# Kernel tuning notes

Hardware: AMD Instinct MI355X
Metric: run time of the kernel (lower is better)

## Reference

```python
"""One inference step of a hybrid diffusion / flow-matching backbone (context-as-prefix, adaLN).

Each of the DEPTH layers runs three token mixers in parallel on the same RMS-normalised,
adaLN-modulated input, all fed by ONE combined input projection:
  A) 2-D neighbourhood attention over the latent grid (8 heads x 64) with a learned per-head
     relative-position bias; latent queries additionally attend to ALL context keys in the same softmax.
  B) multi-scale pooling mixer (4 channel groups, centred mean windows 2/4/8/16, minus token).
  C) Conformer convolution module (GLU -> depthwise conv width 31 -> LayerNorm -> swish).
Each branch is projected to D_MODEL, merged with per-channel sigmoid gates (from the input), then one
output projection; gated residual; then a SwiGLU FFN sub-layer; one final RMSNorm.
Context tokens use c_ctx for modulation and only see context tokens; latent tokens use c.

Inputs:
  x_prompt (BATCH, SEQ, D_MODEL)        context tokens of new requests (group i)
  x_sample (DEC_BATCH, DEC_SEQ, D_MODEL) noisy latent tokens (group ii), grid width GRID_W
  cache_k, cache_v (DEC_BATCH, DEPTH, PAST_LEN, NA_HEADS, NA_HEAD_DIM) cached context keys / values
  c (DEC_BATCH, D_MODEL) conditioning vectors; c_ctx (D_MODEL,) learned context conditioning
  followed by the per-layer weights (stacked over DEPTH) and final_g.
Output tuple:
  (y_prompt (BATCH, SEQ, D_MODEL),
   y_sample (DEC_BATCH, DEC_SEQ, D_MODEL),
   new_k (BATCH, DEPTH, SEQ, NA_HEADS, NA_HEAD_DIM),
   new_v (BATCH, DEPTH, SEQ, NA_HEADS, NA_HEAD_DIM))
"""
import jax, jax.numpy as jnp
from jax import lax
import numpy as np

D_MODEL = 1024
BATCH = 16
SEQ = 256
DEPTH = 4
DEC_BATCH = 2
DEC_SEQ = 1024
PAST_LEN = 256

GRID_W = 64
NA_HEADS = 8
NA_HEAD_DIM = D_MODEL // 16
NA_WIDTH = NA_HEADS * NA_HEAD_DIM
NA_KH = 8
NA_KW = 16
POOL_WINDOWS = (2, 4, 8, 16)
POOL_GROUPS = 4
POOL_WIDTH = D_MODEL // 4
POOL_GROUP_DIM = POOL_WIDTH // POOL_GROUPS
CONV_WIDTH = D_MODEL // 4
CONV_K = 31
N_BRANCH = 3
N_IN = 3 * NA_WIDTH + POOL_WIDTH + 2 * CONV_WIDTH + N_BRANCH * D_MODEL
FFN_HIDDEN = ((8 * D_MODEL + 3 * 256 - 1) // (3 * 256)) * 256
N_MOD = 6
EPS = 1e-6
NEG_INF = -1e30


def _rmsnorm(x, g):
    xf = x.astype(jnp.float32)
    y = xf * lax.rsqrt(jnp.mean(xf * xf, axis=-1, keepdims=True) + EPS)
    return (y * g.astype(jnp.float32)).astype(x.dtype)


def _layernorm(x, g, b):
    xf = x.astype(jnp.float32)
    mu = jnp.mean(xf, axis=-1, keepdims=True)
    xc = xf - mu
    y = xc * lax.rsqrt(jnp.mean(xc * xc, axis=-1, keepdims=True) + EPS)
    return (y * g.astype(jnp.float32) + b.astype(jnp.float32)).astype(x.dtype)


def _modulation(cond, w_mod, b_mod):
    m = jax.nn.silu(cond) @ w_mod + b_mod
    return jnp.split(m[:, None, :], N_MOD, axis=-1)


def _split_in(u):
    B, L, _ = u.shape
    bounds = np.cumsum([NA_WIDTH, NA_WIDTH, NA_WIDTH, POOL_WIDTH, 2 * CONV_WIDTH]).tolist()
    q, k, v, p_in, c_in, g_in = jnp.split(u, bounds, axis=-1)
    shp = (B, L, NA_HEADS, NA_HEAD_DIM)
    return q.reshape(shp), k.reshape(shp), v.reshape(shp), p_in, c_in, g_in


def _context_attention(q, k, v):
    B, L, H, dh = q.shape
    s = jnp.einsum('bqhd,bkhd->bhqk', q, k).astype(jnp.float32) * (dh ** -0.5)
    p = jax.nn.softmax(s, axis=-1).astype(v.dtype)
    return jnp.einsum('bhqk,bkhd->bqhd', p, v).reshape(B, L, H * dh)


def _neighbourhood_attention(q, k, v, k_ctx, v_ctx, rpb):
    B, L, H, dh = q.shape
    rows = L // GRID_W
    kh = min(NA_KH, rows)
    r = jnp.arange(rows)
    row_start = jnp.clip(r - kh // 2, 0, rows - kh)
    row_idx = row_start[:, None] + jnp.arange(kh)[None, :]
    c = jnp.arange(GRID_W)
    col_start = jnp.clip(c - NA_KW // 2, 0, GRID_W - NA_KW)
    col_in = (c[None, :] >= col_start[:, None]) & (c[None, :] < col_start[:, None] + NA_KW)
    qg = q.reshape(B, rows, GRID_W, H, dh)
    kg = k.reshape(B, rows, GRID_W, H, dh)[:, row_idx]
    vg = v.reshape(B, rows, GRID_W, H, dh)[:, row_idx]
    scale = dh ** -0.5
    s_loc = jnp.einsum('brqhd,brjkhd->bhrqjk', qg, kg).astype(jnp.float32) * scale
    ri = (row_idx - r[:, None]) + NA_KH - 1
    ci = jnp.clip(c[None, :] - c[:, None], -(NA_KW - 1), NA_KW - 1) + NA_KW - 1
    bias = rpb[:, ri[:, None, :, None], ci[None, :, None, :]]
    s_loc = jnp.where(col_in[None, None, None, :, None, :],
                      s_loc + bias[None].astype(jnp.float32), NEG_INF)
    s_ctx = jnp.einsum('brqhd,bchd->bhrqc', qg, k_ctx).astype(jnp.float32) * scale
    n_loc = kh * GRID_W
    s = jnp.concatenate([s_loc.reshape(B, H, rows, GRID_W, n_loc), s_ctx], axis=-1)
    p = jax.nn.softmax(s, axis=-1)
    p_loc = p[..., :n_loc].reshape(B, H, rows, GRID_W, kh, GRID_W).astype(v.dtype)
    p_ctx = p[..., n_loc:].astype(v.dtype)
    o = (jnp.einsum('bhrqjk,brjkhd->brqhd', p_loc, vg)
         + jnp.einsum('bhrqc,bchd->brqhd', p_ctx, v_ctx))
    return o.reshape(B, L, H * dh)


def _pool_mixer(p_in, w_pool, pool_scale):
    B, L, C = p_in.shape
    pf = p_in.astype(jnp.float32)
    cs = jnp.concatenate([jnp.zeros((B, 1, C), jnp.float32), lax.cumsum(pf, axis=1)], axis=1)
    t = jnp.arange(L)
    outs = []
    for g, w in enumerate(POOL_WINDOWS):
        lo = jnp.clip(t - w // 2, 0, L)
        hi = jnp.clip(t - w // 2 + w, 0, L)
        seg = cs[:, :, g * POOL_GROUP_DIM:(g + 1) * POOL_GROUP_DIM]
        cnt = (hi - lo).astype(jnp.float32)[None, :, None]
        outs.append((seg[:, hi] - seg[:, lo]) / cnt)
    pooled = (jnp.concatenate(outs, axis=-1) - pf).astype(p_in.dtype)
    y = jnp.einsum('blgc,gcd->blgd', pooled.reshape(B, L, POOL_GROUPS, POOL_GROUP_DIM), w_pool)
    return y.reshape(B, L, POOL_WIDTH) * pool_scale


def _conv_mixer(c_in, w_dw, b_dw, conv_norm_g, conv_norm_b):
    a, g = jnp.split(c_in, 2, axis=-1)
    h = a * jax.nn.sigmoid(g)
    h = lax.conv_general_dilated(h, w_dw[:, None, :], window_strides=(1,),
                                 padding=[(CONV_K // 2, CONV_K // 2)],
                                 dimension_numbers=('NWC', 'WIO', 'NWC'),
                                 feature_group_count=CONV_WIDTH) + b_dw
    h = _layernorm(h, conv_norm_g, conv_norm_b)
    return jax.nn.silu(h)


def _layer(x, mod, k_ctx, v_ctx, norm1_g, norm2_g, w_in, b_gate, rpb, w_oa, w_pool, pool_scale,
           w_ob, w_dw, b_dw, conv_norm_g, conv_norm_b, w_oc, w_out, w_gu, w_down):
    shift1, scale1, gate1, shift2, scale2, gate2 = mod
    B, L, D = x.shape
    h = _rmsnorm(x, norm1_g) * (1 + scale1) + shift1
    u = h @ w_in
    q, k, v, p_in, c_in, g_in = _split_in(u)
    if k_ctx is None:
        y_a = _context_attention(q, k, v)
        kv_out = (k, v)
    else:
        y_a = _neighbourhood_attention(q, k, v, k_ctx, v_ctx, rpb)
        kv_out = None
    y_a = y_a @ w_oa
    y_b = _pool_mixer(p_in, w_pool, pool_scale) @ w_ob
    y_c = _conv_mixer(c_in, w_dw, b_dw, conv_norm_g, conv_norm_b) @ w_oc
    gates = jax.nn.sigmoid(g_in + b_gate).reshape(B, L, N_BRANCH, D)
    merged = gates[:, :, 0] * y_a + gates[:, :, 1] * y_b + gates[:, :, 2] * y_c
    x = x + gate1 * (merged @ w_out)
    h2 = _rmsnorm(x, norm2_g) * (1 + scale2) + shift2
    a, b = jnp.split(h2 @ w_gu, 2, axis=-1)
    x = x + gate2 * ((jax.nn.silu(a) * b) @ w_down)
    return x, kv_out


def setup_inputs(seed: int = 0) -> dict:
    key = jax.random.key(seed)
    ks = jax.random.split(key, 32)

    def nrm(k, shape, scale):
        return scale * jax.random.normal(k, shape, jnp.float32)

    D = D_MODEL
    kv_shape = (DEC_BATCH, DEPTH, PAST_LEN, NA_HEADS, NA_HEAD_DIM)
    return {
        "x_prompt": nrm(ks[0], (BATCH, SEQ, D), 1.0),
        "x_sample": nrm(ks[1], (DEC_BATCH, DEC_SEQ, D), 1.0),
        "cache_k": nrm(ks[2], kv_shape, 1.0),
        "cache_v": nrm(ks[3], kv_shape, 1.0),
        "c": nrm(ks[4], (DEC_BATCH, D), 1.0),
        "c_ctx": nrm(ks[5], (D,), 1.0),
        "w_mod": nrm(ks[6], (DEPTH, D, N_MOD * D), 0.5 * D ** -0.5),
        "b_mod": nrm(ks[7], (DEPTH, N_MOD * D), 0.02),
        "norm1_g": 1.0 + nrm(ks[8], (DEPTH, D), 0.05),
        "norm2_g": 1.0 + nrm(ks[9], (DEPTH, D), 0.05),
        "w_in": nrm(ks[10], (DEPTH, D, N_IN), D ** -0.5),
        "b_gate": nrm(ks[11], (DEPTH, N_BRANCH * D), 0.02),
        "rpb": nrm(ks[12], (DEPTH, NA_HEADS, 2 * NA_KH - 1, 2 * NA_KW - 1), 0.1),
        "w_oa": nrm(ks[13], (DEPTH, NA_WIDTH, D), NA_WIDTH ** -0.5),
        "w_pool": nrm(ks[14], (DEPTH, POOL_GROUPS, POOL_GROUP_DIM, POOL_GROUP_DIM), POOL_GROUP_DIM ** -0.5),
        "pool_scale": 1.0 + nrm(ks[15], (DEPTH, POOL_WIDTH), 0.05),
        "w_ob": nrm(ks[16], (DEPTH, POOL_WIDTH, D), POOL_WIDTH ** -0.5),
        "w_dw": nrm(ks[17], (DEPTH, CONV_K, CONV_WIDTH), CONV_K ** -0.5),
        "b_dw": nrm(ks[18], (DEPTH, CONV_WIDTH), 0.02),
        "conv_norm_g": 1.0 + nrm(ks[19], (DEPTH, CONV_WIDTH), 0.05),
        "conv_norm_b": nrm(ks[20], (DEPTH, CONV_WIDTH), 0.02),
        "w_oc": nrm(ks[21], (DEPTH, CONV_WIDTH, D), CONV_WIDTH ** -0.5),
        "w_out": nrm(ks[22], (DEPTH, D, D), D ** -0.5),
        "w_gu": nrm(ks[23], (DEPTH, D, 2 * FFN_HIDDEN), D ** -0.5),
        "w_down": nrm(ks[24], (DEPTH, FFN_HIDDEN, D), FFN_HIDDEN ** -0.5),
        "final_g": 1.0 + nrm(ks[25], (D,), 0.05),
    }


def reference(x_prompt, x_sample, cache_k, cache_v, c, c_ctx, w_mod, b_mod, norm1_g, norm2_g,
              w_in, b_gate, rpb, w_oa, w_pool, pool_scale, w_ob, w_dw, b_dw, conv_norm_g,
              conv_norm_b, w_oc, w_out, w_gu, w_down, final_g):
    xp = x_prompt
    xs = x_sample
    ks_out, vs_out = [], []
    for l in range(DEPTH):
        prm = dict(norm1_g=norm1_g[l], norm2_g=norm2_g[l], w_in=w_in[l], b_gate=b_gate[l],
                   rpb=rpb[l], w_oa=w_oa[l], w_pool=w_pool[l], pool_scale=pool_scale[l],
                   w_ob=w_ob[l], w_dw=w_dw[l], b_dw=b_dw[l], conv_norm_g=conv_norm_g[l],
                   conv_norm_b=conv_norm_b[l], w_oc=w_oc[l], w_out=w_out[l], w_gu=w_gu[l],
                   w_down=w_down[l])
        mod_ctx = _modulation(c_ctx[None, :], w_mod[l], b_mod[l])
        mod_lat = _modulation(c, w_mod[l], b_mod[l])
        xp, kv = _layer(xp, mod_ctx, None, None, **prm)
        xs, _ = _layer(xs, mod_lat, cache_k[:, l], cache_v[:, l], **prm)
        ks_out.append(kv[0])
        vs_out.append(kv[1])
    y_prompt = _rmsnorm(xp, final_g)
    y_sample = _rmsnorm(xs, final_g)
    new_k = jnp.stack(ks_out, axis=1)
    new_v = jnp.stack(vs_out, axis=1)
    return (y_prompt, y_sample, new_k, new_v)
```

## Files before the change

kernel.hip:

```cpp
#include <hip/hip_runtime.h>
#include <cstdio>
#include <cstdint>

#ifndef MK_PER_PHASE
#define MK_PER_PHASE 0
#endif

#ifndef MK_REPEAT
#define MK_REPEAT 0
#endif
#define MK_REPS(bit) ((MK_REPEAT >> (bit)) & 1 ? 2 : 1)
#ifndef MK_VAR
#define MK_VAR 0
#endif

constexpr int D = 1024, MP = 4096, MS = 2048, M = MP + MS, DEPTH = 4;
constexpr int NIN = 5376, FFN = 2816, NGU = 2 * FFN, NMOD = 6 * D;
constexpr int NAW = 512, PW = 256, CW = 256, CONVK = 31;
constexpr float EPS = 1e-6f;
constexpr float LOG2E = 1.4426950408889634f;
constexpr float QSCALE = 0.125f * LOG2E;

constexpr size_t MiB = 1u << 20;
constexpr size_t WS_CTL = 0, CTL_ZERO_BYTES = 5 * MiB / 4;
// ... 48 lines not shown
__device__ __forceinline__ float wave_sum(float v) {
#pragma unroll
    for (int o = 1; o < 64; o <<= 1) v += __shfl_xor(v, o);
    return v;
}
__device__ __forceinline__ int pos_of_key(int t) { return (t & ~12) | ((t & 4) << 1) | ((t & 8) >> 1); }
__device__ __forceinline__ int mod_row_of_pm(int pm) { return pm < 16 ? 0 : 1 + ((pm - 16) >> 2); }

namespace pg8 {
constexpr int BM = 256, BK = 64, HALF = 128, HTB = HALF * BK * 2  , STAGE_BYTES = 8 * HTB, NXCD = 8, WGM = 4;
__host__ __device__ __forceinline__ int lds_byte(int r, int c) { return r * 128 + ((((c >> 3) ^ (r >> 1)) & 7) << 4) + (c & 7) * 2; }
__host__ __device__ __forceinline__ void stage_rc(int b, int& R, int& C) { R = b >> 7; C = (((b >> 4) ^ (R >> 1)) & 7) * 8; }
__host__ __device__ __forceinline__ int perm32(int rho) { const int n = rho >> 4, i = rho & 15; return 8 * (i >> 2) + 4 * n + (i & 3); }

struct Unit { int pm, pn, k0, nt, kind, half; };
struct Gemm { const bf16_t* A; const bf16_t* Bt; int lda, ldb; };

struct TileOrder {
    int nM, nN, nwg, G, c, nt;
    __device__ void init(int M_, int N_, int K_, int G_, int c_) { nM = M_ / BM; nN = N_ / BM; nwg = nM * nN; G = G_; c = c_; nt = K_ / BK; }
    __device__ bool next(int i, Unit& u) const {
        const long L = (long)i * G + c; if (L >= nwg) return false;
        int wgid = (int)L; { const int q = nwg / NXCD, r = nwg % NXCD, xcd = wgid % NXCD, off = wgid / NXCD; wgid = (xcd < r ? xcd * (q + 1) : r * (q + 1) + (xcd - r) * q) + off; }
        const int nig = WGM * nN, gid = wgid / nig, fm = gid * WGM, gsz = (nM - fm) < WGM ? (nM - fm) : WGM;
        u.pm = fm + ((wgid % nig) % gsz); u.pn = (wgid % nig) / gsz; u.k0 = 0; u.nt = nt; u.kind = 0; u.half = 0; return true;
    }
};
struct TileOrderGU {
    int nM, nN, nwg, nw, c, nt;
    __device__ void init(int M_, int N_, int K_, int nw_, int c_) { nM = M_ / BM; nN = N_ / BM; nwg = nM * nN; nw = nw_; c = c_; nt = K_ / BK; }
    __device__ __forceinline__ void done(const Unit&, int) const {}
    __device__ void tile_of(int L, Unit& u) const {
        const int wgid = (L % NXCD) * (nwg / NXCD) + L / NXCD;
        const int nig = WGM * nN, gid = wgid / nig, fm = gid * WGM, gsz = (nM - fm) < WGM ? (nM - fm) : WGM;
        u.pm = fm + ((wgid % nig) % gsz); u.pn = (wgid % nig) / gsz; u.k0 = 0; u.nt = nt; u.kind = 0;
    }
    __device__ bool next(int i, Unit& u) const {
        if (c >= nw || i > 2) return false;
        if (i < 2) { tile_of(i * nw + c, u); u.half = 0; return true; }
        const int j = c >> 3, per = (nwg - 2 * nw) / NXCD;
        if (j >= 2 * per) return false;
        tile_of(2 * nw + (j >> 1) * NXCD + (c & 7), u); u.half = 1 + (j & 1); return true;
    }
};

struct PanelOrder {
    int c, nseg, ka, na, kb, nb, kc, nc;
    __device__ bool next(int i, Unit& u) const {
        if (c >= 96 || i >= nseg) return false;
        const int T = (c & 7) * 12 + (c >> 3);
        u.pm = T >> 2; u.pn = T & 3; u.k0 = i == 0 ? ka : (i == 1 ? kb : kc); u.nt = i == 0 ? na : (i == 1 ? nb : nc); u.kind = i; u.half = 0; return true;
    }
};

template <class Epi, class Sched>
__device__ __forceinline__ void gemm_phase(LAS unsigned char* lds, const Gemm g, const Sched& S, const Epi& E) {
    int tid = threadIdx.x; asm volatile("" : "+v"(tid));
    const int wid = __builtin_amdgcn_readfirstlane(tid >> 6), lane = tid & 63, wr = wid >> 2, wc = wid & 3, fr = lane & 15, fq = lane >> 4;
    unsigned voffA[2], voffB[2];
#pragma unroll
    for (int i = 0; i < 2; ++i) { int R, C; stage_rc(tid * 16 + i * 8192, R, C); const int Rb = (R & ~31) + perm32(R & 31);
        voffA[i] = (unsigned)(R * g.lda + C) * 2u; voffB[i] = (unsigned)(Rb * g.ldb + C) * 2u; }
    const size_t kstep = (size_t)(BK * 2);
    const size_t hstepA = (size_t)HALF * g.lda * 2, hstepB = (size_t)HALF * g.ldb * 2;
    const size_t tstepA = 2 * hstepA, tstepB = 2 * hstepB;
    const unsigned ldsw = (unsigned)wid * 1024u;
    const int aoffk[2] = {lds_byte(wr * 64 + fr, fq * 8), lds_byte(wr * 64 + fr, fq * 8 + 32)}, boffk[2] = {lds_byte(wc * 32 + fr, fq * 8), lds_byte(wc * 32 + fr, fq * 8 + 32)};
#define PG8_SA(b, h) (((b) * 2 + (h)) * HTB)
// ... 576 lines not shown
        }
    }
    const f32x4 lg = *(const f32x4*)(P.cng + 4 * lane), lb = *(const f32x4*)(P.cnb + 4 * lane);
    float s1[T], s2[T];
#pragma unroll
    for (int tt = 0; tt < T; ++tt) s1[tt] = (acc[tt][0] + acc[tt][1]) + (acc[tt][2] + acc[tt][3]);
#pragma unroll
    for (int o = 1; o < 64; o <<= 1)
#pragma unroll
        for (int tt = 0; tt < T; ++tt) s1[tt] += __shfl_xor(s1[tt], o);
#pragma unroll
    for (int tt = 0; tt < T; ++tt) { const float mu = s1[tt] * (1.0f / CW); acc[tt] = acc[tt] - mu; s2[tt] = (acc[tt][0] * acc[tt][0] + acc[tt][1] * acc[tt][1]) + (acc[tt][2] * acc[tt][2] + acc[tt][3] * acc[tt][3]); }
#pragma unroll
    for (int o = 1; o < 64; o <<= 1)
#pragma unroll
        for (int tt = 0; tt < T; ++tt) s2[tt] += __shfl_xor(s2[tt], o);
#pragma unroll
    for (int tt = 0; tt < T; ++tt) {
        const float rstd = 1.0f / sqrtf(s2[tt] * (1.0f / CW) + EPS);
        f32x4 y = acc[tt] * rstd * lg + lb;
#pragma unroll
        for (int e = 0; e < 4; ++e) y[e] = y[e] * sigmoidf_(y[e]);
        u32x2 o; o.x = pk2(y[0], y[1]); o.y = pk2(y[2], y[3]);
        *(u32x2*)(P.Abr + (size_t)(row0 + tt) * D + 768 + 4 * lane) = o;
    }
}

#define XB_TMO      128
#define XB_XCNT(j)  (256  + 64 * (j))
#define XB_XSUB(j)  (1280 + 64 * (j))
#define XB_XGEN(j)  (2304 + 64 * (j))
#define XB_TOP      3328
#define XB_TOPGEN   3392
#define XCD_BAR_WORDS 3456
#define XB_SPIN_CAP (1u << 18)
__device__ __forceinline__ unsigned xb_ld(unsigned* p)              { return __hip_atomic_load(p, __ATOMIC_RELAXED, __HIP_MEMORY_SCOPE_AGENT); }
__device__ __forceinline__ unsigned xb_add(unsigned* p, unsigned v) { return __hip_atomic_fetch_add(p, v, __ATOMIC_RELAXED, __HIP_MEMORY_SCOPE_AGENT); }
__device__ __forceinline__ unsigned xb_xcc_id() { return (unsigned)__builtin_amdgcn_s_getreg((3 << 11) | 20) & 0xFu; }
#define XB_SPIN(cond, bar) do { unsigned _sp = 0; while (cond) { __builtin_amdgcn_s_sleep(1); \
    if ((++_sp & 255u) == 0u) { if (xb_ld(&(bar)[XB_TMO])) break; if (_sp > XB_SPIN_CAP) { atomicAdd(&(bar)[XB_TMO], 1u); break; } } } } while (0)
struct XcdBarrier { unsigned* bar; unsigned x; unsigned nloc, nx; };
__device__ __forceinline__ XcdBarrier xcd_barrier_post(unsigned* bar) {
    XcdBarrier b; b.bar = bar; b.x = xb_xcc_id(); b.nloc = 0u; b.nx = 0u;
    if (threadIdx.x == 0) (void)xb_add(&bar[XB_XCNT(b.x)], 1u);
    return b;
}
__device__ __forceinline__ void xcd_barrier_complete(unsigned* bar, unsigned x, unsigned& nloc, unsigned& nx) {
    const unsigned G = gridDim.x * gridDim.y * gridDim.z;
    unsigned sum, cnt, mine, sp = 0u;
    for (;;) {
        sum = 0u; cnt = 0u; mine = 0u;
#pragma unroll
        for (unsigned j = 0; j < 16; ++j) { const unsigned c = xb_ld(&bar[XB_XCNT(j)]); sum += c; cnt += (c > 0u) ? 1u : 0u; mine = (j == x) ? c : mine; }
        if (sum == G) break;
        __builtin_amdgcn_s_sleep(1);
        if ((++sp & 255u) == 0u) { if (xb_ld(&bar[XB_TMO])) break; if (sp > XB_SPIN_CAP) { atomicAdd(&bar[XB_TMO], 1u); break; } }
    }
    nloc = mine > 0u ? mine : 1u; nx = cnt > 0u ? cnt : 1u;
}
__device__ __forceinline__ void xcd_barrier(XcdBarrier& b) {
    asm volatile("s_waitcnt vmcnt(0)" ::: "memory");
    __syncthreads();
    if (threadIdx.x == 0) {
        unsigned* bar = b.bar;
        __builtin_amdgcn_s_waitcnt(0);
        unsigned nloc = b.nloc, nx = b.nx;
        if (nloc == 0u) { xcd_barrier_complete(bar, b.x, nloc, nx); b.nloc = nloc; b.nx = nx; }
        const unsigned old = xb_add(&bar[XB_XSUB(b.x)], 1u);
        const unsigned gen = old / nloc;
        if (old + 1u == (gen + 1u) * nloc) {
            __builtin_amdgcn_fence(__ATOMIC_RELEASE, "agent");
            asm volatile("s_waitcnt vmcnt(0)" ::: "memory");
            const unsigned og = xb_add(&bar[XB_TOP], 1u);
            const unsigned tg = og / nx;
            if (og + 1u == (tg + 1u) * nx) xb_add(&bar[XB_TOPGEN], 1u);
            else XB_SPIN(xb_ld(&bar[XB_TOPGEN]) == tg, bar);
            __builtin_amdgcn_fence(__ATOMIC_ACQUIRE, "agent");
            xb_add(&bar[XB_XGEN(b.x)], 1u);
            asm volatile("s_waitcnt vmcnt(0)" ::: "memory");
        } else {
            XB_SPIN(xb_ld(&bar[XB_XGEN(b.x)]) == gen, bar);
            __builtin_amdgcn_fence(__ATOMIC_ACQUIRE, "agent");
            asm volatile("s_waitcnt vmcnt(0)" ::: "memory");
        }
    }
    __syncthreads();
}

constexpr int TP_PITCH = 65, TP_BYTES = 64 * TP_PITCH * 4;
template <bool WITH_C, bool GU_PERM>
__device__ __forceinline__ void transpose_item(const float* W, int N, bf16_t* WT, int ldt, int kcol0, LAS float* scr, int item, int lane,
                                               const float* shraw  , const float* shb  , float* csum  ) {
    const int nblk = N / 64, kb = item / nblk, nb = item % nblk, k0 = 64 * kb, n0 = 64 * nb;
    {
        const int r4 = lane >> 4, c4 = lane & 15;
        f32x4 v[16];
#pragma unroll
        for (int i = 0; i < 16; ++i) v[i] = __builtin_nontemporal_load((const f32x4*)(W + (size_t)(k0 + 4 * i + r4) * N + n0 + 4 * c4));
#pragma unroll
        for (int i = 0; i < 16; ++i) { LAS float* p = scr + (4 * i + r4) * TP_PITCH + 4 * c4; p[0] = v[i][0]; p[1] = v[i][1]; p[2] = v[i][2]; p[3] = v[i][3]; }
    }
    const int c = lane & 7, nn = lane >> 3;
    f32x4 sh[3][2];
    if (WITH_C) {
#pragma unroll
        for (int r = 0; r < 3; ++r)
#pragma unroll
            for (int h = 0; h < 2; ++h) sh[r][h] = *(const f32x4*)(shraw + (size_t)r * NMOD + k0 + 8 * c + 4 * h) + *(const f32x4*)(shb + k0 + 8 * c + 4 * h);
    }
    LDS_WAIT(); asm volatile("" ::: "memory");
#pragma unroll
    for (int j = 0; j < 8; ++j) {
        const int n = 8 * j + nn; const LAS float* s = scr + (8 * c) * TP_PITCH + n;
        float w[8];
#pragma unroll
        for (int q = 0; q < 8; ++q) w[q] = s[q * TP_PITCH];
        u32x4 o; o.x = pk2(w[0], w[1]); o.y = pk2(w[2], w[3]); o.z = pk2(w[4], w[5]); o.w = pk2(w[6], w[7]);
        int nrow = n0 + n;
// ... 17 lines not shown
#ifndef MK_TAIL
#define MK_TAIL I_LAYER
#endif
constexpr int I_TAIL = MK_TAIL, I_HEAD = I_LAYER - I_TAIL;
constexpr int I_MIX = (I_TAIL >= 512) ? 512 : 0;
#ifndef MK_BG1
#define MK_BG1 1536
#endif
constexpr int I_BG1 = MK_BG1;
static_assert(I_HEAD + I_BG1 <= I_LAYER - I_MIX, "background split");
#define TRANSPOSE_LAYER_ITEM(l_, r0_, scr_, lane_) do { const int tl_ = (l_); int tr_ = (r0_); \
        const float* shraw1_ = MODRAW + (size_t)(tl_ * 3) * NMOD; const float* shraw2_ = MODRAW + (size_t)(tl_ * 3) * NMOD + 3 * D; \
        if (tr_ < I_IN) { transpose_item<true, false>(w_in + (size_t)tl_ * D * NIN, NIN, WIN + (size_t)tl_ * NIN * D, D, 0, scr_, tr_, lane_, shraw1_, b_mod + (size_t)tl_ * NMOD, C1 + (size_t)(tl_ * 3) * NIN); break; } tr_ -= I_IN; \
        if (tr_ < I_GU) { transpose_item<true, true>(w_gu + (size_t)tl_ * D * NGU, NGU, WGU + (size_t)tl_ * NGU * D, D, 0, scr_, tr_, lane_, shraw2_, b_mod + (size_t)tl_ * NMOD + 3 * D, C2 + (size_t)(tl_ * 3) * NGU); break; } tr_ -= I_GU; \
        if (tr_ < I_DN) { transpose_item<false, false>(w_down + (size_t)tl_ * FFN * D, D, WDN + (size_t)tl_ * D * FFN, FFN, 0, scr_, tr_, lane_, nullptr, nullptr, nullptr); break; } tr_ -= I_DN; \
        if (tr_ < I_OUT) { transpose_item<false, false>(w_out + (size_t)tl_ * D * D, D, WOUT + (size_t)tl_ * D * D, D, 0, scr_, tr_, lane_, nullptr, nullptr, nullptr); break; } tr_ -= I_OUT; \
        if (tr_ < I_OA) { transpose_item<false, false>(w_oa + (size_t)tl_ * NAW * D, D, WBR + (size_t)tl_ * D * D, D, 0, scr_, tr_, lane_, nullptr, nullptr, nullptr); break; } tr_ -= I_OA; \
        transpose_item<false, false>(w_oc + (size_t)tl_ * CW * D, D, WBR + (size_t)tl_ * D * D, D, 768, scr_, tr_, lane_, nullptr, nullptr, nullptr); } while (0)
constexpr int LDS_BYTES = 163840;
static_assert(8 * TP_BYTES <= LDS_BYTES, "LDS map");
constexpr int NPHASE = 2 + 6 * DEPTH + 1;

struct Args {
    const float* in[26]; float* out; unsigned char* ws; int ph_lo, ph_hi;
};

__global__ void __launch_bounds__(NWAVES * 64, 2) fwd_kernel(Args args) {
    extern __shared__ __attribute__((aligned(16))) unsigned char lds_raw[];
    LAS unsigned char* lds = (LAS unsigned char*)lds_raw;
    const int tid = threadIdx.x, lane = tid & 63, wave = __builtin_amdgcn_readfirstlane(tid >> 6);
    const int G = gridDim.x, bx = blockIdx.x;
    const int vcu = (G % 8 == 0) ? (bx % 8) * (G / 8) + bx / 8 : bx;
    const int gw = vcu * NWAVES + wave, NGW = G * NWAVES;
    unsigned char* ws = args.ws;
    float* ctlf = (float*)(ws + WS_CTL);
    const float* x_prompt = args.in[0]; const float* x_sample = args.in[1]; const float* cache_k = args.in[2]; const float* cache_v = args.in[3];
    const float* cvec = args.in[4]; const float* c_ctx = args.in[5]; const float* w_mod = args.in[6]; const float* b_mod = args.in[7];
    const float* norm1_g = args.in[8]; const float* norm2_g = args.in[9]; const float* w_in = args.in[10]; const float* b_gate = args.in[11];
    const float* rpb = args.in[12]; const float* w_oa = args.in[13]; const float* w_pool = args.in[14]; const float* pool_scale = args.in[15];
    const float* w_ob = args.in[16]; const float* w_dw = args.in[17]; const float* b_dw = args.in[18]; const float* conv_norm_g = args.in[19];
    const float* conv_norm_b = args.in[20]; const float* w_oc = args.in[21]; const float* w_out = args.in[22]; const float* w_gu = args.in[23];
    const float* w_down = args.in[24]; const float* final_g = args.in[25];
    float* MODRAW = ctlf + CF_MODRAW; float* C1 = ctlf + CF_C1; float* C2 = ctlf + CF_C2; float* RSS = ctlf + CF_RSS;
    float* MODT = (float*)(ws + WS_MODT);
    bf16_t* WIN = (bf16_t*)(ws + WS_WIN); bf16_t* WGU = (bf16_t*)(ws + WS_WGU); bf16_t* WDN = (bf16_t*)(ws + WS_WDN); bf16_t* WBR = (bf16_t*)(ws + WS_WBR); bf16_t* WOUT = (bf16_t*)(ws + WS_WOUT);
    float* X = (float*)(ws + WS_X); bf16_t* XG = (bf16_t*)(ws + WS_XG);
    bf16_t* Qb = (bf16_t*)(ws + WS_Q); bf16_t* Kb = (bf16_t*)(ws + WS_K); bf16_t* VT = (bf16_t*)(ws + WS_VT); bf16_t* KC = (bf16_t*)(ws + WS_KC); bf16_t* VTC = (bf16_t*)(ws + WS_VTC);
    bf16_t* PIN = (bf16_t*)(ws + WS_PIN); bf16_t* CIN = (bf16_t*)(ws + WS_CIN); bf16_t* GT = (bf16_t*)(ws + WS_G); bf16_t* ABR = (bf16_t*)(ws + WS_ABR);
    float* MF = (float*)(ws + WS_MF); bf16_t* MB = (bf16_t*)(ws + WS_MB); bf16_t* ACT = (bf16_t*)(ws + WS_ACT);

#if !MK_PER_PHASE
    XcdBarrier bar = xcd_barrier_post((unsigned*)(ws + WS_CTL) + CW_BAR);
#define GRID_BAR() xcd_barrier(bar)
#else
#define GRID_BAR() do {} while (0)
#endif
    const int lo = args.ph_lo, hi = args.ph_hi;
#define IN(k) (lo <= (k) && (k) < hi)
#define SEAM(k) do { if (IN(k) && IN((k) + 1)) GRID_BAR(); } while (0)

    for (int rep_ = 0; rep_ < MK_REPS(4); ++rep_) { if (rep_) GRID_BAR();
    float* MODRAW_W = rep_ ? MF : MODRAW; float* C1_W = rep_ ? MF + DEPTH * 3 * NMOD : C1; float* C2_W = rep_ ? MF + DEPTH * 3 * (NMOD + NIN) : C2;
    if (IN(0)) {
        LAS float* sil = (LAS float*)lds; LAS float* red = (LAS float*)(lds + 16384);
        for (int i = tid; i < 3 * D; i += NWAVES * 64) { const float s = i < D ? c_ctx[i] : cvec[i - D]; sil[i] = s * sigmoidf_(s); }
        __syncthreads();
        for (int it = vcu; it < DEPTH * 24 * 8; it += G) {
            const int l = it / 192, rem = it % 192, nc = rem >> 3, kq = rem & 7, k0 = kq * 128 + wave * 16, n0 = nc * 256 + 4 * lane;
            const float* wp = w_mod + ((size_t)l * D + k0) * NMOD + n0;
            f32x4 w[16];
#pragma unroll
            for (int kk = 0; kk < 16; ++kk) w[kk] = __builtin_nontemporal_load((const f32x4*)(wp + (size_t)kk * NMOD));
            f32x4 a0 = {0.f, 0.f, 0.f, 0.f}, a1 = a0, a2 = a0;
#pragma unroll
            for (int kk = 0; kk < 16; ++kk) { a0 += sil[k0 + kk] * w[kk]; a1 += sil[D + k0 + kk] * w[kk]; a2 += sil[2 * D + k0 + kk] * w[kk]; }
#pragma unroll
            for (int e = 0; e < 4; ++e) { red[(wave * 12 + e) * 64 + lane] = a0[e]; red[(wave * 12 + 4 + e) * 64 + lane] = a1[e]; red[(wave * 12 + 8 + e) * 64 + lane] = a2[e]; }
            __syncthreads();
            for (int o = tid; o < 12 * 64; o += NWAVES * 64) {
                float s = 0.f;
#pragma unroll
                for (int ww = 0; ww < 8; ++ww) s += red[ww * 768 + o];
                const int q = o >> 6, ln = o & 63, r = q >> 2, e = q & 3;
                atomicAdd(MODRAW_W + (size_t)(l * 3 + r) * NMOD + nc * 256 + 4 * ln + e, s);
            }
            __syncthreads();
        }
    }
    SEAM(0);

    if (IN(1)) {
        LAS float* scr = (LAS float*)(lds + wave * TP_BYTES);
        constexpr int I_T = I_LAYER + (DEPTH - 1) * I_HEAD;
        constexpr int I_OB = DEPTH * 16 * 4 * 8;
        constexpr int I_X = M;
        constexpr int I_KC = DEPTH * 2 * 256;
        constexpr int I_VC = DEPTH * 2 * 8 * 4;
        constexpr int I_MT = DEPTH * 3 * 6 * 4;
        constexpr int I_ALL = I_T + I_OB + I_X + I_KC + I_VC + I_MT;
        for (int it0 = gw; it0 < I_ALL; it0 += NGW) {
            int it = it0;
            if (it < I_T) {
                if (it < I_LAYER) TRANSPOSE_LAYER_ITEM(0, it, scr, lane);
                else if constexpr (I_HEAD > 0) { const int q = it - I_LAYER; TRANSPOSE_LAYER_ITEM(1 + q / I_HEAD, q % I_HEAD, scr, lane); }
                continue;
            }
            it -= I_T;
            if (it < I_OB) {
                const int l = it / 512, rem = it % 512, nch = rem >> 5, g = (rem >> 3) & 3, cc = rem & 7, n = nch * 64 + lane;
                float a[8];
#pragma unroll
                for (int c = 0; c < 8; ++c) a[c] = 0.f;
                const float* wp = w_pool + ((size_t)(l * 4 + g) * 64 + cc * 8) * 64;
                for (int d = 0; d < 64; ++d) {
                    const float wb = w_ob[((size_t)l * PW + g * 64 + d) * D + n] * pool_scale[l * PW + g * 64 + d];
#pragma unroll
                    for (int c = 0; c < 8; ++c) a[c] += wp[c * 64 + d] * wb;
                }
                u32x4 o; o.x = pk2(a[0], a[1]); o.y = pk2(a[2], a[3]); o.z = pk2(a[4], a[5]); o.w = pk2(a[6], a[7]);
                *(u32x4*)(WBR + ((size_t)l * D + n) * D + 512 + g * 64 + cc * 8) = o;
                continue;
            }
            it -= I_OB;
            if (it < I_X) {
// ... 31 lines not shown
                bf16_t* dst = VTC + ((size_t)((l * 2 + bs) * 8 + h) * 64) * 256 + pos_of_key(key);
#pragma unroll
                for (int d4 = 0; d4 < 16; ++d4) {
                    const f32x4 v = *(const f32x4*)(src + 4 * d4);
                    const unsigned w0 = pk2(v[0], v[1]), w1 = pk2(v[2], v[3]);
                    dst[(size_t)(4 * d4 + 0) * 256] = (bf16_t)(w0 & 0xffff); dst[(size_t)(4 * d4 + 1) * 256] = (bf16_t)(w0 >> 16);
                    dst[(size_t)(4 * d4 + 2) * 256] = (bf16_t)(w1 & 0xffff); dst[(size_t)(4 * d4 + 3) * 256] = (bf16_t)(w1 >> 16);
                }
                continue;
            }
            it -= I_VC;
            {
                const int q = it & 3, which = (it >> 2) % 6, lr = it / 24, l = lr / 3, col = q * 256 + 4 * lane;
                const float* mraw = MODRAW + (size_t)lr * NMOD; const float* bm = b_mod + (size_t)l * NMOD;
                f32x4 v;
                if (which == 0) v = *(const f32x4*)(norm1_g + (size_t)l * D + col) * (*(const f32x4*)(mraw + D + col) + *(const f32x4*)(bm + D + col) + 1.0f);
                else if (which == 1) v = *(const f32x4*)(mraw + col) + *(const f32x4*)(bm + col);
                else if (which == 2) v = *(const f32x4*)(mraw + 2 * D + col) + *(const f32x4*)(bm + 2 * D + col);
                else if (which == 3) v = *(const f32x4*)(norm2_g + (size_t)l * D + col) * (*(const f32x4*)(mraw + 4 * D + col) + *(const f32x4*)(bm + 4 * D + col) + 1.0f);
                else if (which == 4) v = *(const f32x4*)(mraw + 3 * D + col) + *(const f32x4*)(bm + 3 * D + col);
                else v = *(const f32x4*)(mraw + 5 * D + col) + *(const f32x4*)(bm + 5 * D + col);
                *(f32x4*)(MODT + ((size_t)lr * 6 + which) * D + col) = v;
            }
        }
        LDS_WAIT(); __syncthreads();
    }
    }
    SEAM(1);

    for (int l = 0; l < DEPTH; ++l) {
        const int p0 = 2 + 6 * l;
        const float* modt_l = MODT + (size_t)l * 3 * 6 * D;
        for (int rep_ = 0; rep_ < MK_REPS(0); ++rep_) { if (rep_) GRID_BAR();
        if (IN(p0)) {
            pg8::Gemm g{XG, WIN + (size_t)l * NIN * D, D, D};
            pg8::TileOrder S; S.init(M, NIN, D, G, bx);
            EpiIn E{RSS + (size_t)(2 * l) * M, C1 + (size_t)(l * 3) * NIN, b_gate + (size_t)l * 3072, Qb, Kb, VT, PIN, CIN, GT,
                    args.out + OUT_K + (size_t)l * 256 * 512, args.out + OUT_V + (size_t)l * 256 * 512};
            pg8::gemm_phase<EpiIn, pg8::TileOrder>(lds, g, S, E);
        }
        }
        SEAM(p0);
        for (int rep_ = 0; rep_ < MK_REPS(1); ++rep_) { if (rep_) GRID_BAR();
        if (IN(p0 + 1)) {
            AttnPtrs AP{Qb, Kb, VT, KC + (size_t)l * 2 * 256 * 512, VTC + (size_t)l * 2 * 8 * 64 * 256, ABR};
            PcPtrs PP{PIN, CIN, w_dw + (size_t)l * CONVK * CW, b_dw + (size_t)l * CW, conv_norm_g + (size_t)l * CW, conv_norm_b + (size_t)l * CW, ABR};
            int lane_p = lane; asm volatile("" : "+v"(lane_p));
            if (vcu < 128) {
                LAS float* rpl = (LAS float*)(lds + 1024); LAS float* parts = (LAS float*)(lds + 16384);
                LAS unsigned char* kl = lds + 53248; LAS unsigned char* vl = kl + PA_K_BYTES;
                const float* rpb_l = rpb + (size_t)l * 8 * 15 * 31;
                for (int i = wave * 64 + lane_p; i < 8 * 15 * 31; i += NWAVES * 64) rpl[i] = rpb_l[i] * LOG2E;
                if (!(rep_ && MK_VAR == 1)) attn_sample_block(AP, kl, vl, rpl, parts, vcu, wave, lane_p);
                { const int pu = vcu * NWAVES + wave; if (pu < 768 && !(rep_ && (MK_VAR == 4 || MK_VAR == 5))) pool_unit(PP, pu, lane_p); }
            } else {
                LAS float* wl = (LAS float*)lds; LAS unsigned char* kl = lds + 49152; LAS unsigned char* vl = kl + PA_K_BYTES;
                const int bh = vcu - 128;
                for (int i = wave * 64 + lane_p; i < 47 * CW / 4; i += NWAVES * 64) { const int j = i / (CW / 4) - 7;
                    *(LAS f32x4*)(wl + 4 * i) = (j >= 0 && j < CONVK) ? *(const f32x4*)(PP.wdw + 4 * (i - 7 * (CW / 4))) : (f32x4){0.f, 0.f, 0.f, 0.f}; }
                { StageRegs R; attn_stage_load(R, AP.K + (size_t)((bh >> 3) * 256) * NAW + (bh & 7) * 64, AP.Vt + (size_t)(bh * 64) * 256, 256, 256, wave * 64 + lane_p); attn_stage_store(R, 256, kl, vl, wave * 64 + lane_p); }
                LDS_WAIT(); __syncthreads();
                if (!(rep_ && (MK_VAR == 2 || MK_VAR == 5))) attn_prompt_lds(AP, kl, vl, bh, wave, lane_p);
                { const int it = bh * NWAVES + wave;
                    if (it < 768) { if (!(rep_ && (MK_VAR == 3 || MK_VAR == 5))) conv_unit(PP, wl, it, lane_p); } }
                if (I_MIX > 0 && bh >= 96 && l + 1 < DEPTH && !rep_) {
                    __syncthreads();
                    LAS float* scr = (LAS float*)(lds + wave * TP_BYTES);
#pragma unroll 1
                    for (int r = I_LAYER - I_MIX + (bh - 96) * NWAVES + wave; r < I_LAYER; r += 32 * NWAVES) TRANSPOSE_LAYER_ITEM(l + 1, r, scr, lane_p);
                    LDS_WAIT();
                }
            }
            __syncthreads();
        }
        }
        SEAM(p0 + 1);
        const int t192 = (bx & 7) * 32 + (bx >> 3), pm192 = t192 >> 3, pn192 = t192 & 7;
        const bool has192 = (G == 256);
        for (int rep_ = 0; rep_ < MK_REPS(2); ++rep_) { if (rep_) GRID_BAR();
        if (IN(p0 + 2)) {
            EpiBranch192 E{GT, MB};
            if (has192) g192::gemm<EpiBranch192>(lds, ABR, D, WBR + (size_t)l * D * D, D, pm192, pn192, 16, E);
        }
        }
        SEAM(p0 + 2);
        for (int rep_ = 0; rep_ < MK_REPS(5); ++rep_) { if (rep_) GRID_BAR();
        if (IN(p0 + 3)) {
            EpiRes192 E{rep_ ? MF : X, rep_ ? ACT : XG, modt_l + 2 * D, modt_l + 3 * D, rep_ ? (float*)ABR : RSS + (size_t)(2 * l + 1) * M};
            if (has192) g192::gemm<EpiRes192>(lds, MB, D, WOUT + (size_t)l * D * D, D, pm192, pn192, 16, E);
        }
        }
        SEAM(p0 + 3);
        for (int rep_ = 0; rep_ < MK_REPS(3); ++rep_) { if (rep_) GRID_BAR();
        if (IN(p0 + 4)) {
            pg8::Gemm g{XG, WGU + (size_t)l * NGU * D, D, D};
            const bool bg = (I_TAIL > 0 && l + 1 < DEPTH && G == 256);
            const int nw = bg ? 232 : 256;
            pg8::TileOrderGU S; S.init(M, NGU, D, nw, bx);
            EpiGU E{RSS + (size_t)(2 * l + 1) * M, C2 + (size_t)(l * 3) * NGU, ACT};
            pg8::gemm_phase<EpiGU, pg8::TileOrderGU>(lds, g, S, E);
            if (bg && bx >= 128) {
                int lane_b = lane; asm volatile("" : "+v"(lane_b));
                LAS float* scr = (LAS float*)(lds + wave * TP_BYTES);
                const bool conv_only = bx >= nw;
                const int r0 = conv_only ? I_HEAD + (bx - 232) * NWAVES + wave : I_HEAD + I_BG1 + (bx - 128) * NWAVES + wave;
                const int r1 = conv_only ? I_HEAD + I_BG1 : I_LAYER - I_MIX, rs = conv_only ? 24 * NWAVES : 104 * NWAVES;
#pragma unroll 1
                for (int r = r0; r < r1; r += rs) TRANSPOSE_LAYER_ITEM(l + 1, r, scr, lane_b);
                LDS_WAIT(); __syncthreads();
            }
        }
        }
        SEAM(p0 + 4);
        for (int rep_ = 0; rep_ < MK_REPS(6); ++rep_) { if (rep_) GRID_BAR();
        if (IN(p0 + 5)) {
            EpiRes192 E{rep_ ? MF : X, rep_ ? MB : XG, modt_l + 5 * D, MODT + (size_t)((l + 1) % DEPTH) * 3 * 6 * D, rep_ ? (float*)ABR : RSS + (size_t)(2 * l + 2) * M};
            if (has192) g192::gemm<EpiRes192>(lds, ACT, FFN, WDN + (size_t)l * D * FFN, FFN, pm192, pn192, FFN / 64, E);
        }
        }
        SEAM(p0 + 5);
    }
    if (IN(NPHASE - 1)) {
        for (int row = gw; row < M; row += NGW) {
            const float rinv = 1.0f / sqrtf(RSS[(size_t)8 * M + row] * (1.0f / D) + EPS);
#pragma unroll
            for (int j = 0; j < 4; ++j) {
                const int col = 256 * j + 4 * lane;
                const f32x4 v = *(const f32x4*)(X + (size_t)row * D + col) * rinv * *(const f32x4*)(final_g + col);
                __builtin_nontemporal_store(v, (f32x4*)(args.out + OUT_Y + (size_t)row * D + col));
            }
        }
    }
#undef IN
#undef SEAM
}

extern "C" void kernel_launch(void* const* d_in, const int* in_sizes, int n_in, void* d_out, int out_size, void* d_ws, size_t ws_size, hipStream_t stream) {
    static int grid = 0;
    if (grid == 0) {
        if (n_in != 26 || ws_size < WS_END) { fprintf(stderr, "kernel_launch: expected 26 inputs and >= %zu bytes of workspace; got %d, %zu\n", (size_t)WS_END, n_in, ws_size); grid = -1; return; }
        int dev = 0, cus = 0;
        if (hipGetDevice(&dev) != hipSuccess || hipDeviceGetAttribute(&cus, hipDeviceAttributeMultiprocessorCount, dev) != hipSuccess) { grid = -1; return; }
        if (hipFuncSetAttribute((const void*)fwd_kernel, hipFuncAttributeMaxDynamicSharedMemorySize, LDS_BYTES) != hipSuccess) { fprintf(stderr, "kernel_launch: hipFuncSetAttribute failed\n"); grid = -1; return; }
        (void)hipGetLastError();
        grid = cus;
    }
    if (grid < 0) return;
    (void)hipMemsetAsync((char*)d_ws + WS_CTL, 0, CTL_ZERO_BYTES, stream);
    Args a{};
    for (int i = 0; i < 26; ++i) a.in[i] = (const float*)d_in[i];
    a.out = (float*)d_out; a.ws = (unsigned char*)d_ws;
#if MK_PER_PHASE
    for (int p = 0; p < NPHASE; ++p) { a.ph_lo = p; a.ph_hi = p + 1; hipLaunchKernelGGL(fwd_kernel, dim3(grid), dim3(NWAVES * 64), LDS_BYTES, stream, a); }
#else
    a.ph_lo = 0; a.ph_hi = NPHASE;
    hipLaunchKernelGGL(fwd_kernel, dim3(grid), dim3(NWAVES * 64), LDS_BYTES, stream, a);
#endif
}
```

Measured before the change: 1.310 ms.

## Replace grid barriers with XCD-local barriers between XCD-partitioned GEMM phases

Adds an XCD-local barrier that only synchronises the 32 workgroups on one XCD, used between the branch, output, gate-up and down GEMM phases whose tiles are assigned per XCD. It is enabled only when a runtime check confirms blockIdx maps to XCC id and the grid is 256, and otherwise falls back to the full grid barrier. It also reloads kernel argument pointers from the kernarg segment in each phase to cut register pressure, and hardcodes the gate-up tile grouping to 3. The cost removed is cross-XCD barrier latency; the risk is a correctness hazard if any phase actually reads data written by other XCDs.

```diff
diff --git a/kernel.hip b/kernel.hip
--- a/kernel.hip
+++ b/kernel.hip
@@ -104,8 +104,8 @@
     __device__ __forceinline__ void done(const Unit&, int) const {}
     __device__ void tile_of(int L, Unit& u) const {
         const int wgid = (L % NXCD) * (nwg / NXCD) + L / NXCD;
-        const int nig = WGM * nN, gid = wgid / nig, fm = gid * WGM, gsz = (nM - fm) < WGM ? (nM - fm) : WGM;
-        u.pm = fm + ((wgid % nig) % gsz); u.pn = (wgid % nig) / gsz; u.k0 = 0; u.nt = nt; u.kind = 0;
+        const int nig = 3 * nN, gid = wgid / nig, fm = gid * 3;
+        u.pm = fm + ((wgid % nig) % 3); u.pn = (wgid % nig) / 3; u.k0 = 0; u.nt = nt; u.kind = 0;
     }
     __device__ bool next(int i, Unit& u) const {
         if (c >= nw || i > 2) return false;
@@ -748,7 +748,9 @@
 #define XB_XGEN(j)  (2304 + 64 * (j))
 #define XB_TOP      3328
 #define XB_TOPGEN   3392
-#define XCD_BAR_WORDS 3456
+#define XB_LCNT(j)  (3456 + 64 * (j))
+#define XB_MISMATCH 4480
+#define XCD_BAR_WORDS 4544
 #define XB_SPIN_CAP (1u << 18)
 __device__ __forceinline__ unsigned xb_ld(unsigned* p)              { return __hip_atomic_load(p, __ATOMIC_RELAXED, __HIP_MEMORY_SCOPE_AGENT); }
 __device__ __forceinline__ unsigned xb_add(unsigned* p, unsigned v) { return __hip_atomic_fetch_add(p, v, __ATOMIC_RELAXED, __HIP_MEMORY_SCOPE_AGENT); }
@@ -756,12 +758,18 @@
 #define XB_SPIN(cond, bar) do { unsigned _sp = 0; while (cond) { __builtin_amdgcn_s_sleep(1); \
     if ((++_sp & 255u) == 0u) { if (xb_ld(&(bar)[XB_TMO])) break; if (_sp > XB_SPIN_CAP) { atomicAdd(&(bar)[XB_TMO], 1u); break; } } } } while (0)
 struct XcdBarrier { unsigned* bar; unsigned x; unsigned nloc, nx; };
+#define XB_LOCAL_OK 0x80000000u
 __device__ __forceinline__ XcdBarrier xcd_barrier_post(unsigned* bar) {
     XcdBarrier b; b.bar = bar; b.x = xb_xcc_id(); b.nloc = 0u; b.nx = 0u;
-    if (threadIdx.x == 0) (void)xb_add(&bar[XB_XCNT(b.x)], 1u);
+    asm volatile("" : "+s"(b.x));
+    if (threadIdx.x == 0) {
+        if (b.x != (blockIdx.x & 7u) || gridDim.x != 256u) { (void)xb_add(&bar[XB_MISMATCH], 1u); asm volatile("s_waitcnt vmcnt(0)" ::: "memory"); }
+        (void)xb_add(&bar[XB_XCNT(b.x)], 1u);
+    }
     return b;
 }
 __device__ __forceinline__ void xcd_barrier_complete(unsigned* bar, unsigned x, unsigned& nloc, unsigned& nx) {
+    asm volatile("" : "+s"(bar));
     const unsigned G = gridDim.x * gridDim.y * gridDim.z;
     unsigned sum, cnt, mine, sp = 0u;
     for (;;) {
@@ -774,15 +782,15 @@
     }
     nloc = mine > 0u ? mine : 1u; nx = cnt > 0u ? cnt : 1u;
 }
-__device__ __forceinline__ void xcd_barrier(XcdBarrier& b) {
-    asm volatile("s_waitcnt vmcnt(0)" ::: "memory");
-    __syncthreads();
-    if (threadIdx.x == 0) {
-        unsigned* bar = b.bar;
+__device__ __forceinline__ void xcd_barrier_t0(XcdBarrier& b) {
+    {
+        unsigned* bar = b.bar; asm volatile("" : "+s"(bar));
+        unsigned bx_ = b.x; asm volatile("" : "+s"(bx_));
         __builtin_amdgcn_s_waitcnt(0);
         unsigned nloc = b.nloc, nx = b.nx;
-        if (nloc == 0u) { xcd_barrier_complete(bar, b.x, nloc, nx); b.nloc = nloc; b.nx = nx; }
-        const unsigned old = xb_add(&bar[XB_XSUB(b.x)], 1u);
+        if (nloc == 0u) { xcd_barrier_complete(bar, bx_, nloc, nx); b.nloc = nloc; b.nx = nx | ((nloc == 32u && xb_ld(&bar[XB_MISMATCH]) == 0u) ? XB_LOCAL_OK : 0u); }
+        nx &= ~XB_LOCAL_OK;
+        const unsigned old = xb_add(&bar[XB_XSUB(bx_)], 1u);
         const unsigned gen = old / nloc;
         if (old + 1u == (gen + 1u) * nloc) {
             __builtin_amdgcn_fence(__ATOMIC_RELEASE, "agent");
@@ -792,14 +800,39 @@
             if (og + 1u == (tg + 1u) * nx) xb_add(&bar[XB_TOPGEN], 1u);
             else XB_SPIN(xb_ld(&bar[XB_TOPGEN]) == tg, bar);
             __builtin_amdgcn_fence(__ATOMIC_ACQUIRE, "agent");
-            xb_add(&bar[XB_XGEN(b.x)], 1u);
+            xb_add(&bar[XB_XGEN(bx_)], 1u);
             asm volatile("s_waitcnt vmcnt(0)" ::: "memory");
         } else {
-            XB_SPIN(xb_ld(&bar[XB_XGEN(b.x)]) == gen, bar);
+            XB_SPIN(xb_ld(&bar[XB_XGEN(bx_)]) == gen, bar);
             __builtin_amdgcn_fence(__ATOMIC_ACQUIRE, "agent");
             asm volatile("s_waitcnt vmcnt(0)" ::: "memory");
         }
     }
+}
+__device__ __forceinline__ void xcd_barrier(XcdBarrier& b) {
+    asm volatile("s_waitcnt vmcnt(0)" ::: "memory");
+    __syncthreads();
+    if (threadIdx.x == 0) xcd_barrier_t0(b);
+    b.nloc = __builtin_amdgcn_readfirstlane(b.nloc); b.nx = __builtin_amdgcn_readfirstlane(b.nx);
+    __syncthreads();
+}
+__device__ __forceinline__ void xcd_local_barrier(XcdBarrier& b, unsigned k  ) {
+    asm volatile("s_waitcnt vmcnt(0)" ::: "memory");
+    __syncthreads();
+    if (threadIdx.x == 0) {
+        if (b.nx & XB_LOCAL_OK) {
+            __builtin_amdgcn_s_waitcnt(0);
+            unsigned* lb = b.bar; asm volatile("" : "+s"(lb));
+            unsigned lx = b.x; asm volatile("" : "+s"(lx));
+            unsigned* c = &lb[XB_LCNT(lx)];
+            const unsigned target = k * 32u;
+            (void)xb_add(c, 1u);
+            XB_SPIN(xb_ld(c) < target, lb);
+            __builtin_amdgcn_fence(__ATOMIC_ACQUIRE, "agent");
+            asm volatile("s_waitcnt vmcnt(0)" ::: "memory");
+        } else xcd_barrier_t0(b);
+    }
+    b.nloc = __builtin_amdgcn_readfirstlane(b.nloc); b.nx = __builtin_amdgcn_readfirstlane(b.nx);
     __syncthreads();
 }
 
@@ -883,36 +916,78 @@
     const int G = gridDim.x, bx = blockIdx.x;
     const int vcu = (G % 8 == 0) ? (bx % 8) * (G / 8) + bx / 8 : bx;
     const int gw = vcu * NWAVES + wave, NGW = G * NWAVES;
-    unsigned char* ws = args.ws;
-    float* ctlf = (float*)(ws + WS_CTL);
-    const float* x_prompt = args.in[0]; const float* x_sample = args.in[1]; const float* cache_k = args.in[2]; const float* cache_v = args.in[3];
-    const float* cvec = args.in[4]; const float* c_ctx = args.in[5]; const float* w_mod = args.in[6]; const float* b_mod = args.in[7];
-    const float* norm1_g = args.in[8]; const float* norm2_g = args.in[9]; const float* w_in = args.in[10]; const float* b_gate = args.in[11];
-    const float* rpb = args.in[12]; const float* w_oa = args.in[13]; const float* w_pool = args.in[14]; const float* pool_scale = args.in[15];
-    const float* w_ob = args.in[16]; const float* w_dw = args.in[17]; const float* b_dw = args.in[18]; const float* conv_norm_g = args.in[19];
-    const float* conv_norm_b = args.in[20]; const float* w_oc = args.in[21]; const float* w_out = args.in[22]; const float* w_gu = args.in[23];
-    const float* w_down = args.in[24]; const float* final_g = args.in[25];
-    float* MODRAW = ctlf + CF_MODRAW; float* C1 = ctlf + CF_C1; float* C2 = ctlf + CF_C2; float* RSS = ctlf + CF_RSS;
-    float* MODT = (float*)(ws + WS_MODT);
-    bf16_t* WIN = (bf16_t*)(ws + WS_WIN); bf16_t* WGU = (bf16_t*)(ws + WS_WGU); bf16_t* WDN = (bf16_t*)(ws + WS_WDN); bf16_t* WBR = (bf16_t*)(ws + WS_WBR); bf16_t* WOUT = (bf16_t*)(ws + WS_WOUT);
-    float* X = (float*)(ws + WS_X); bf16_t* XG = (bf16_t*)(ws + WS_XG);
-    bf16_t* Qb = (bf16_t*)(ws + WS_Q); bf16_t* Kb = (bf16_t*)(ws + WS_K); bf16_t* VT = (bf16_t*)(ws + WS_VT); bf16_t* KC = (bf16_t*)(ws + WS_KC); bf16_t* VTC = (bf16_t*)(ws + WS_VTC);
-    bf16_t* PIN = (bf16_t*)(ws + WS_PIN); bf16_t* CIN = (bf16_t*)(ws + WS_CIN); bf16_t* GT = (bf16_t*)(ws + WS_G); bf16_t* ABR = (bf16_t*)(ws + WS_ABR);
-    float* MF = (float*)(ws + WS_MF); bf16_t* MB = (bf16_t*)(ws + WS_MB); bf16_t* ACT = (bf16_t*)(ws + WS_ACT);
+    typedef const Args __attribute__((address_space(4))) * ArgsP;
+    ArgsP KAP = (ArgsP)__builtin_amdgcn_kernarg_segment_ptr();
+#define PHASE_PTRS() asm volatile("" : "+s"(KAP))
+#define WSB (KAP->ws)
+#define ctlf ((float*)(WSB + WS_CTL))
+#define x_prompt (KAP->in[0])
+#define x_sample (KAP->in[1])
+#define cache_k (KAP->in[2])
+#define cache_v (KAP->in[3])
+#define cvec (KAP->in[4])
+#define c_ctx (KAP->in[5])
+#define w_mod (KAP->in[6])
+#define b_mod (KAP->in[7])
+#define norm1_g (KAP->in[8])
+#define norm2_g (KAP->in[9])
+#define w_in (KAP->in[10])
+#define b_gate (KAP->in[11])
+#define rpb (KAP->in[12])
+#define w_oa (KAP->in[13])
+#define w_pool (KAP->in[14])
+#define pool_scale (KAP->in[15])
+#define w_ob (KAP->in[16])
+#define w_dw (KAP->in[17])
+#define b_dw (KAP->in[18])
+#define conv_norm_g (KAP->in[19])
+#define conv_norm_b (KAP->in[20])
+#define w_oc (KAP->in[21])
+#define w_out (KAP->in[22])
+#define w_gu (KAP->in[23])
+#define w_down (KAP->in[24])
+#define final_g (KAP->in[25])
+#define MODRAW (ctlf + CF_MODRAW)
+#define C1 (ctlf + CF_C1)
+#define C2 (ctlf + CF_C2)
+#define RSS (ctlf + CF_RSS)
+#define MODT ((float*)(WSB + WS_MODT))
+#define WIN ((bf16_t*)(WSB + WS_WIN))
+#define WGU ((bf16_t*)(WSB + WS_WGU))
+#define WDN ((bf16_t*)(WSB + WS_WDN))
+#define WBR ((bf16_t*)(WSB + WS_WBR))
+#define WOUT ((bf16_t*)(WSB + WS_WOUT))
+#define X ((float*)(WSB + WS_X))
+#define XG ((bf16_t*)(WSB + WS_XG))
+#define Qb ((bf16_t*)(WSB + WS_Q))
+#define Kb ((bf16_t*)(WSB + WS_K))
+#define VT ((bf16_t*)(WSB + WS_VT))
+#define KC ((bf16_t*)(WSB + WS_KC))
+#define VTC ((bf16_t*)(WSB + WS_VTC))
+#define PIN ((bf16_t*)(WSB + WS_PIN))
+#define CIN ((bf16_t*)(WSB + WS_CIN))
+#define GT ((bf16_t*)(WSB + WS_G))
+#define ABR ((bf16_t*)(WSB + WS_ABR))
+#define MF ((float*)(WSB + WS_MF))
+#define MB ((bf16_t*)(WSB + WS_MB))
+#define ACT ((bf16_t*)(WSB + WS_ACT))
 
 #if !MK_PER_PHASE
-    XcdBarrier bar = xcd_barrier_post((unsigned*)(ws + WS_CTL) + CW_BAR);
+    XcdBarrier bar = xcd_barrier_post((unsigned*)(args.ws + WS_CTL) + CW_BAR);
 #define GRID_BAR() xcd_barrier(bar)
+#define LOCAL_BAR(k) xcd_local_barrier(bar, (unsigned)(k))
 #else
 #define GRID_BAR() do {} while (0)
+#define LOCAL_BAR(k) do {} while (0)
 #endif
     const int lo = args.ph_lo, hi = args.ph_hi;
 #define IN(k) (lo <= (k) && (k) < hi)
 #define SEAM(k) do { if (IN(k) && IN((k) + 1)) GRID_BAR(); } while (0)
+#define SEAML(k, n) do { if (IN(k) && IN((k) + 1)) LOCAL_BAR(n); } while (0)
 
     for (int rep_ = 0; rep_ < MK_REPS(4); ++rep_) { if (rep_) GRID_BAR();
     float* MODRAW_W = rep_ ? MF : MODRAW; float* C1_W = rep_ ? MF + DEPTH * 3 * NMOD : C1; float* C2_W = rep_ ? MF + DEPTH * 3 * (NMOD + NIN) : C2;
-    if (IN(0)) {
+    if (IN(0)) { PHASE_PTRS();
         LAS float* sil = (LAS float*)lds; LAS float* red = (LAS float*)(lds + 16384);
         for (int i = tid; i < 3 * D; i += NWAVES * 64) { const float s = i < D ? c_ctx[i] : cvec[i - D]; sil[i] = s * sigmoidf_(s); }
         __syncthreads();
@@ -940,7 +1015,7 @@
     }
     SEAM(0);
 
-    if (IN(1)) {
+    if (IN(1)) { PHASE_PTRS();
         LAS float* scr = (LAS float*)(lds + wave * TP_BYTES);
         constexpr int I_T = I_LAYER + (DEPTH - 1) * I_HEAD;
         constexpr int I_OB = DEPTH * 16 * 4 * 8;
@@ -1038,7 +1113,7 @@
         const int p0 = 2 + 6 * l;
         const float* modt_l = MODT + (size_t)l * 3 * 6 * D;
         for (int rep_ = 0; rep_ < MK_REPS(0); ++rep_) { if (rep_) GRID_BAR();
-        if (IN(p0)) {
+        if (IN(p0)) { PHASE_PTRS();
             pg8::Gemm g{XG, WIN + (size_t)l * NIN * D, D, D};
             pg8::TileOrder S; S.init(M, NIN, D, G, bx);
             EpiIn E{RSS + (size_t)(2 * l) * M, C1 + (size_t)(l * 3) * NIN, b_gate + (size_t)l * 3072, Qb, Kb, VT, PIN, CIN, GT,
@@ -1048,7 +1123,7 @@
         }
         SEAM(p0);
         for (int rep_ = 0; rep_ < MK_REPS(1); ++rep_) { if (rep_) GRID_BAR();
-        if (IN(p0 + 1)) {
+        if (IN(p0 + 1)) { PHASE_PTRS();
             AttnPtrs AP{Qb, Kb, VT, KC + (size_t)l * 2 * 256 * 512, VTC + (size_t)l * 2 * 8 * 64 * 256, ABR};
             PcPtrs PP{PIN, CIN, w_dw + (size_t)l * CONVK * CW, b_dw + (size_t)l * CW, conv_norm_g + (size_t)l * CW, conv_norm_b + (size_t)l * CW, ABR};
             int lane_p = lane; asm volatile("" : "+v"(lane_p));
@@ -1084,21 +1159,21 @@
         const int t192 = (bx & 7) * 32 + (bx >> 3), pm192 = t192 >> 3, pn192 = t192 & 7;
         const bool has192 = (G == 256);
         for (int rep_ = 0; rep_ < MK_REPS(2); ++rep_) { if (rep_) GRID_BAR();
-        if (IN(p0 + 2)) {
+        if (IN(p0 + 2)) { PHASE_PTRS();
             EpiBranch192 E{GT, MB};
             if (has192) g192::gemm<EpiBranch192>(lds, ABR, D, WBR + (size_t)l * D * D, D, pm192, pn192, 16, E);
         }
         }
-        SEAM(p0 + 2);
+        SEAML(p0 + 2, 3 * l + 1);
         for (int rep_ = 0; rep_ < MK_REPS(5); ++rep_) { if (rep_) GRID_BAR();
-        if (IN(p0 + 3)) {
+        if (IN(p0 + 3)) { PHASE_PTRS();
             EpiRes192 E{rep_ ? MF : X, rep_ ? ACT : XG, modt_l + 2 * D, modt_l + 3 * D, rep_ ? (float*)ABR : RSS + (size_t)(2 * l + 1) * M};
             if (has192) g192::gemm<EpiRes192>(lds, MB, D, WOUT + (size_t)l * D * D, D, pm192, pn192, 16, E);
         }
         }
-        SEAM(p0 + 3);
+        SEAML(p0 + 3, 3 * l + 2);
         for (int rep_ = 0; rep_ < MK_REPS(3); ++rep_) { if (rep_) GRID_BAR();
-        if (IN(p0 + 4)) {
+        if (IN(p0 + 4)) { PHASE_PTRS();
             pg8::Gemm g{XG, WGU + (size_t)l * NGU * D, D, D};
             const bool bg = (I_TAIL > 0 && l + 1 < DEPTH && G == 256);
             const int nw = bg ? 232 : 256;
@@ -1117,16 +1192,16 @@
             }
         }
         }
-        SEAM(p0 + 4);
+        SEAML(p0 + 4, 3 * l + 3);
         for (int rep_ = 0; rep_ < MK_REPS(6); ++rep_) { if (rep_) GRID_BAR();
-        if (IN(p0 + 5)) {
+        if (IN(p0 + 5)) { PHASE_PTRS();
             EpiRes192 E{rep_ ? MF : X, rep_ ? MB : XG, modt_l + 5 * D, MODT + (size_t)((l + 1) % DEPTH) * 3 * 6 * D, rep_ ? (float*)ABR : RSS + (size_t)(2 * l + 2) * M};
             if (has192) g192::gemm<EpiRes192>(lds, ACT, FFN, WDN + (size_t)l * D * FFN, FFN, pm192, pn192, FFN / 64, E);
         }
         }
         SEAM(p0 + 5);
     }
-    if (IN(NPHASE - 1)) {
+    if (IN(NPHASE - 1)) { PHASE_PTRS();
         for (int row = gw; row < M; row += NGW) {
             const float rinv = 1.0f / sqrtf(RSS[(size_t)8 * M + row] * (1.0f / D) + EPS);
 #pragma unroll
@@ -1138,7 +1213,61 @@
         }
     }
 #undef IN
+#undef PHASE_PTRS
+#undef WSB
+#undef ctlf
+#undef x_prompt
+#undef x_sample
+#undef cache_k
+#undef cache_v
+#undef cvec
+#undef c_ctx
+#undef w_mod
+#undef b_mod
+#undef norm1_g
+#undef norm2_g
+#undef w_in
+#undef b_gate
+#undef rpb
+#undef w_oa
+#undef w_pool
+#undef pool_scale
+#undef w_ob
+#undef w_dw
+#undef b_dw
+#undef conv_norm_g
+#undef conv_norm_b
+#undef w_oc
+#undef w_out
+#undef w_gu
+#undef w_down
+#undef final_g
+#undef MODRAW
+#undef C1
+#undef C2
+#undef RSS
+#undef MODT
+#undef WIN
+#undef WGU
+#undef WDN
+#undef WBR
+#undef WOUT
+#undef X
+#undef XG
+#undef Qb
+#undef Kb
+#undef VT
+#undef KC
+#undef VTC
+#undef PIN
+#undef CIN
+#undef GT
+#undef ABR
+#undef MF
+#undef MB
+#undef ACT
 #undef SEAM
+#undef SEAML
 }
 
 extern "C" void kernel_launch(void* const* d_in, const int* in_sizes, int n_in, void* d_out, int out_size, void* d_ws, size_t ws_size, hipStream_t stream) {
```

Result: faster. 1.266 ms (-3.4%).
